# Performance work log

Hardware: AMD Instinct MI355X
Metric: run time of the kernel (lower is better)

## Reference

```python
"""Hybrid decoder trunk: 4 post-norm (DeepNorm) layers with macaron SwiGLU channel mixers.
Even layers: short gated convolution (A) and S5 diagonal state-space (B) as parallel channel groups
sharing one combined input projection and one output projection. Odd layers: DSA-style sparse
attention (C) with a lightweight indexer, top-k key gathering and partial rotary.
Every layer ends by adding a gated per-layer input embedding.

Inputs:  x (BATCH, SEQ, D_MODEL) f32, p (DEPTH, BATCH, SEQ, 256) f32, positions (BATCH, SEQ) int32, weights.
Output:  (BATCH, SEQ, D_MODEL).
"""
import math
import jax, jax.numpy as jnp
from jax import lax
import numpy as np

D_MODEL = 1024
BATCH = 4
SEQ = 8192
DEPTH = 4

D_FF = 2816
PLE_DIM = 256
CONV_WIDTH = 3
CONV_CH = 512
S5_CH = 512
S5_GROUP = 16
S5_GROUPS = S5_CH // S5_GROUP
S5_STATE = 64
AB_IN = 3 * CONV_CH + S5_CH
N_HEADS = 8
HEAD_DIM = 128
N_KV_HEADS = 2
IDX_HEADS = 8
IDX_DIM = 64
TOPK_MAX = 256
Q_BLOCK = 128
C_SIZES = (N_HEADS * HEAD_DIM, N_KV_HEADS * HEAD_DIM, N_KV_HEADS * HEAD_DIM,
           IDX_HEADS * IDX_DIM, IDX_DIM, IDX_HEADS)
C_SPLITS = tuple(int(v) for v in np.cumsum(C_SIZES)[:-1])
C_IN = int(sum(C_SIZES))
ROPE_THETA = 500000.0
ROT_FRAC = 4
LN_EPS = 1e-5
DN_ALPHA = (2 * DEPTH) ** 0.25
DN_BETA = (8 * DEPTH) ** -0.25
N_EVEN = (DEPTH + 1) // 2
N_ODD = DEPTH // 2


def layer_norm(x, g, b):
    xf = x.astype(jnp.float32)
    mu = jnp.mean(xf, axis=-1, keepdims=True)
    var = jnp.mean(jnp.square(xf - mu), axis=-1, keepdims=True)
    return ((xf - mu) * lax.rsqrt(var + LN_EPS) * g.astype(jnp.float32) + b.astype(jnp.float32)).astype(x.dtype)


def swiglu(x, w1, w3, w2):
    return (jax.nn.silu(x @ w1) * (x @ w3)) @ w2


def rope_tables(positions, rot_dim):
    inv = ROPE_THETA ** (-jnp.arange(0, rot_dim, 2, dtype=jnp.float32) / rot_dim)
    ang = positions.astype(jnp.float32)[..., None] * inv
    return jnp.cos(ang), jnp.sin(ang)


def partial_rope(t, cos, sin):
    half = cos.shape[-1]
    r = 2 * half
    tr = t[..., :r].astype(jnp.float32)
    t1, t2 = tr[..., :half], tr[..., half:]
    rot = jnp.concatenate([t1 * cos - t2 * sin, t2 * cos + t1 * sin], axis=-1).astype(t.dtype)
    return jnp.concatenate([rot, t[..., r:]], axis=-1)


def short_conv_mixer(h, gb, gc, conv_w):
    u = gc * h
    L = u.shape[1]
    up = jnp.pad(u, ((0, 0), (CONV_WIDTH - 1, 0), (0, 0)))
    v = sum(conv_w[j] * up[:, j:j + L] for j in range(CONV_WIDTH))
    return gb * v


def s5_mixer(u, lam_re, lam_im, log_dt, b_re, b_im, c_re, c_im, d_skip, w_glu, b_glu):
    f32 = jnp.float32
    Bt, L, _ = u.shape
    uf = u.astype(f32)
    ug = uf.reshape(Bt, L, S5_GROUPS, S5_GROUP)
    lr = jnp.minimum(lam_re.astype(f32), -1e-4)
    li = lam_im.astype(f32)
    dt = jnp.exp(log_dt.astype(f32))[:, None]
    mag = jnp.exp(lr * dt)
    ab_re = mag * jnp.cos(li * dt)
    ab_im = mag * jnp.sin(li * dt)
    nr, ni = ab_re - 1.0, ab_im
    den = lr * lr + li * li
    f_re = (nr * lr + ni * li) / den
    f_im = (ni * lr - nr * li) / den
    br, bi = b_re.astype(f32), b_im.astype(f32)
    bb_re = f_re[..., None] * br - f_im[..., None] * bi
    bb_im = f_re[..., None] * bi + f_im[..., None] * br
    bu_re = jnp.einsum('blgc,gpc->blgp', ug, bb_re)
    bu_im = jnp.einsum('blgc,gpc->blgp', ug, bb_im)
    a_re = jnp.broadcast_to(ab_re, bu_re.shape)
    a_im = jnp.broadcast_to(ab_im, bu_im.shape)

    def combine(e1, e2):
        a1r, a1i, b1r, b1i = e1
        a2r, a2i, b2r, b2i = e2
        return (a2r * a1r - a2i * a1i, a2r * a1i + a2i * a1r,
                a2r * b1r - a2i * b1i + b2r, a2r * b1i + a2i * b1r + b2i)

    _, _, s_re, s_im = lax.associative_scan(combine, (a_re, a_im, bu_re, bu_im), axis=1)
    y = (jnp.einsum('blgp,gcp->blgc', s_re, c_re.astype(f32))
         - jnp.einsum('blgp,gcp->blgc', s_im, c_im.astype(f32)))
    y = y.reshape(Bt, L, S5_CH) + d_skip.astype(f32) * uf
    z = jax.nn.gelu(y)
    out = z * jax.nn.sigmoid(z @ w_glu.astype(f32) + b_glu.astype(f32))
    return out.astype(u.dtype)


def dsa_mixer(proj, cos_a, sin_a, cos_i, sin_i):
    f32 = jnp.float32
    Bt, L, _ = proj.shape
    q, k, v, qi, ki, wi = jnp.split(proj, C_SPLITS, axis=-1)
    q = partial_rope(q.reshape(Bt, L, N_HEADS, HEAD_DIM), cos_a[:, :, None], sin_a[:, :, None])
    k = partial_rope(k.reshape(Bt, L, N_KV_HEADS, HEAD_DIM), cos_a[:, :, None], sin_a[:, :, None])
    v = v.reshape(Bt, L, N_KV_HEADS, HEAD_DIM)
    qi = partial_rope(qi.reshape(Bt, L, IDX_HEADS, IDX_DIM), cos_i[:, :, None], sin_i[:, :, None])
    ki = partial_rope(ki, cos_i, sin_i).astype(f32)
    wi = wi.astype(f32) * (IDX_HEADS ** -0.5 * IDX_DIM ** -0.5)
    topk = min(TOPK_MAX, L // 4)
    nb = L // Q_BLOCK

    def to_blocks(t):
        return jnp.moveaxis(t.reshape(Bt, nb, Q_BLOCK, *t.shape[2:]), 1, 0)

    t_pos = jnp.arange(L, dtype=jnp.int32).reshape(nb, Q_BLOCK)
    key_pos = jnp.arange(L, dtype=jnp.int32)
    bidx = jnp.arange(Bt)[:, None, None]
    rep = N_HEADS // N_KV_HEADS

    def block(args):
        qb, qib, wb, tb = args
        logits = jax.nn.relu(jnp.einsum('bthd,bsd->bths', qib.astype(f32), ki))
        score = jnp.einsum('bths,bth->bts', logits, wb)
        causal = key_pos[None, :] <= tb[:, None]
        score = jnp.where(causal[None], score, -jnp.inf)
        _, idx = lax.top_k(score, topk)
        valid = idx <= tb[None, :, None]
        k_sel = k[bidx, idx]
        v_sel = v[bidx, idx]
        qg = qb.reshape(Bt, Q_BLOCK, N_KV_HEADS, rep, HEAD_DIM)
        s = jnp.einsum('btgrd,btjgd->btgrj', qg, k_sel).astype(f32) * (HEAD_DIM ** -0.5)
        s = jnp.where(valid[:, :, None, None, :], s, -jnp.inf)
        pr = jax.nn.softmax(s, axis=-1)
        o = jnp.einsum('btgrj,btjgd->btgrd', pr.astype(v.dtype), v_sel)
        return o.reshape(Bt, Q_BLOCK, N_HEADS * HEAD_DIM)

    out = lax.map(block, (to_blocks(q), to_blocks(qi), to_blocks(wi), t_pos))
    return jnp.moveaxis(out, 0, 1).reshape(Bt, L, N_HEADS * HEAD_DIM)


def setup_inputs(seed: int = 0) -> dict:
    key = jax.random.key(seed)
    ks = jax.random.split(key, 32)
    f32 = jnp.float32

    def nrm(i, shape, scale):
        return jax.random.normal(ks[i], shape, f32) * scale

    x = nrm(0, (BATCH, SEQ, D_MODEL), 1.0)
    p = nrm(1, (DEPTH, BATCH, SEQ, PLE_DIM), 1.0)
    offs = jax.random.randint(ks[2], (BATCH, 1), 0, 1024, dtype=jnp.int32)
    positions = offs + jnp.arange(SEQ, dtype=jnp.int32)[None, :]
    ln_g = 1.0 + nrm(3, (DEPTH, 3, D_MODEL), 0.02)
    ln_b = nrm(4, (DEPTH, 3, D_MODEL), 0.02)
    ffn_w1 = nrm(5, (DEPTH, 2, D_MODEL, D_FF), D_MODEL ** -0.5)
    ffn_w3 = nrm(6, (DEPTH, 2, D_MODEL, D_FF), D_MODEL ** -0.5)
    ffn_w2 = nrm(7, (DEPTH, 2, D_FF, D_MODEL), D_FF ** -0.5 * DN_BETA)
    ple_w_proj = nrm(8, (DEPTH, PLE_DIM, D_MODEL), PLE_DIM ** -0.5)
    ple_w_gate = nrm(9, (DEPTH, D_MODEL, D_MODEL), D_MODEL ** -0.5)
    ab_w_in = nrm(10, (N_EVEN, D_MODEL, AB_IN), D_MODEL ** -0.5)
    ab_w_out = nrm(11, (N_EVEN, CONV_CH + S5_CH, D_MODEL), (CONV_CH + S5_CH) ** -0.5 * DN_BETA)
    conv_w = nrm(12, (N_EVEN, CONV_WIDTH, CONV_CH), CONV_WIDTH ** -0.5)
    s5_lam_re = -0.5 + nrm(13, (N_EVEN, S5_GROUPS, S5_STATE), 0.01)
    s5_lam_im = (math.pi * jnp.arange(S5_STATE, dtype=f32))[None, None, :] + nrm(14, (N_EVEN, S5_GROUPS, S5_STATE), 0.01)
    s5_log_dt = jax.random.uniform(ks[15], (N_EVEN, S5_GROUPS), f32, math.log(1e-3), math.log(1e-1))
    s5_b_re = nrm(16, (N_EVEN, S5_GROUPS, S5_STATE, S5_GROUP), (2 * S5_GROUP) ** -0.5)
    s5_b_im = nrm(17, (N_EVEN, S5_GROUPS, S5_STATE, S5_GROUP), (2 * S5_GROUP) ** -0.5)
    s5_c_re = nrm(18, (N_EVEN, S5_GROUPS, S5_GROUP, S5_STATE), S5_STATE ** -0.5)
    s5_c_im = nrm(19, (N_EVEN, S5_GROUPS, S5_GROUP, S5_STATE), S5_STATE ** -0.5)
    s5_d = nrm(20, (N_EVEN, S5_CH), 1.0)
    s5_w_glu = nrm(21, (N_EVEN, S5_CH, S5_CH), S5_CH ** -0.5)
    s5_b_glu = nrm(22, (N_EVEN, S5_CH), 0.02)
    c_w_in = nrm(23, (N_ODD, D_MODEL, C_IN), D_MODEL ** -0.5)
    c_w_out = nrm(24, (N_ODD, N_HEADS * HEAD_DIM, D_MODEL), (N_HEADS * HEAD_DIM) ** -0.5 * DN_BETA)
    return {'x': x, 'p': p, 'positions': positions, 'ln_g': ln_g, 'ln_b': ln_b,
            'ffn_w1': ffn_w1, 'ffn_w3': ffn_w3, 'ffn_w2': ffn_w2,
            'ple_w_proj': ple_w_proj, 'ple_w_gate': ple_w_gate,
            'ab_w_in': ab_w_in, 'ab_w_out': ab_w_out, 'conv_w': conv_w,
            's5_lam_re': s5_lam_re, 's5_lam_im': s5_lam_im, 's5_log_dt': s5_log_dt,
            's5_b_re': s5_b_re, 's5_b_im': s5_b_im, 's5_c_re': s5_c_re, 's5_c_im': s5_c_im,
            's5_d': s5_d, 's5_w_glu': s5_w_glu, 's5_b_glu': s5_b_glu,
            'c_w_in': c_w_in, 'c_w_out': c_w_out}


def reference(x, p, positions, ln_g, ln_b, ffn_w1, ffn_w3, ffn_w2, ple_w_proj, ple_w_gate,
              ab_w_in, ab_w_out, conv_w, s5_lam_re, s5_lam_im, s5_log_dt, s5_b_re, s5_b_im,
              s5_c_re, s5_c_im, s5_d, s5_w_glu, s5_b_glu, c_w_in, c_w_out):
    cos_a, sin_a = rope_tables(positions, HEAD_DIM // ROT_FRAC)
    cos_i, sin_i = rope_tables(positions, IDX_DIM // ROT_FRAC)
    h = x
    for i in range(DEPTH):
        h = layer_norm(DN_ALPHA * h + 0.5 * swiglu(h, ffn_w1[i, 0], ffn_w3[i, 0], ffn_w2[i, 0]),
                       ln_g[i, 0], ln_b[i, 0])
        j = i // 2
        if i % 2 == 0:
            proj = h @ ab_w_in[j]
            hc, gb, gc, u = jnp.split(proj, [CONV_CH, 2 * CONV_CH, 3 * CONV_CH], axis=-1)
            ya = short_conv_mixer(hc, gb, gc, conv_w[j])
            yb = s5_mixer(u, s5_lam_re[j], s5_lam_im[j], s5_log_dt[j], s5_b_re[j], s5_b_im[j],
                          s5_c_re[j], s5_c_im[j], s5_d[j], s5_w_glu[j], s5_b_glu[j])
            mix = jnp.concatenate([ya, yb], axis=-1) @ ab_w_out[j]
        else:
            proj = h @ c_w_in[j]
            mix = dsa_mixer(proj, cos_a, sin_a, cos_i, sin_i) @ c_w_out[j]
        h = layer_norm(DN_ALPHA * h + mix, ln_g[i, 1], ln_b[i, 1])
        h = layer_norm(DN_ALPHA * h + 0.5 * swiglu(h, ffn_w1[i, 1], ffn_w3[i, 1], ffn_w2[i, 1]),
                       ln_g[i, 2], ln_b[i, 2])
        h = h + (p[i] @ ple_w_proj[i]) * jax.nn.sigmoid(h @ ple_w_gate[i])
    return h
```

## Files before the change

kernel.hip:

```cpp
#include <hip/hip_runtime.h>
#include <hip/hip_cooperative_groups.h>
#include <cstdio>
namespace cg = cooperative_groups;

#define LAS __attribute__((address_space(3)))
typedef _Float16 h16;
typedef _Float16 h16x8 __attribute__((ext_vector_type(8)));
typedef _Float16 h16x4 __attribute__((ext_vector_type(4)));
typedef _Float16 h16x2 __attribute__((ext_vector_type(2)));
typedef float f32x4 __attribute__((ext_vector_type(4)));
typedef float f32x2 __attribute__((ext_vector_type(2)));

constexpr int NTOK = 32768, DM = 1024, DFF = 2816, SEQ = 8192, NBATCH = 4, DEPTH = 4;
constexpr float DN_ALPHA = 1.6817928305074292f;
constexpr float LN_EPS = 1e-5f;
constexpr int LDS_BYTES = 147456;

constexpr size_t SZ_W13 = (size_t)5632 * 1024 * 2, SZ_W2T = (size_t)1024 * 2816 * 2, SZ_WPT = (size_t)1024 * 256 * 2, SZ_SQ = (size_t)1024 * 1024 * 2;
constexpr size_t SZ_ABIN = (size_t)2048 * 1024 * 2, SZ_WGLU = (size_t)512 * 512 * 2, SZ_CIN = (size_t)2304 * 1024 * 2;
constexpr size_t SZ_W1M = (size_t)32 * 256 * 512 * 2, SZ_M2 = (size_t)32 * 512 * 640 * 2;
constexpr size_t OFF_W13 = 0;
constexpr size_t OFF_W2T = OFF_W13 + 8 * SZ_W13;
constexpr size_t OFF_WPT = OFF_W2T + 8 * SZ_W2T;
constexpr size_t OFF_WGT = OFF_WPT + 4 * SZ_WPT;
// ... 27 lines not shown
    float* out; unsigned char* ws;
};

__device__ __forceinline__ float sigmoidf_(float x) { return __builtin_amdgcn_rcpf(1.f + __expf(-x)); }
__device__ __forceinline__ float gelu_tanh(float x) { const float u = 0.7978845608028654f * (x + 0.044715f * x * x * x); return 0.5f * x * (2.f - 2.f * __builtin_amdgcn_rcpf(1.f + __expf(2.f * u))); }
__device__ __forceinline__ h16x4 cvt4(f32x4 v) { h16x4 r; r.x = (h16)v.x; r.y = (h16)v.y; r.z = (h16)v.z; r.w = (h16)v.w; return r; }
__device__ __forceinline__ float wave_sum(float v) {
#pragma unroll
    for (int o = 1; o < 64; o <<= 1) v += __shfl_xor(v, o);
    return v;
}
__device__ __forceinline__ void rope_sc(float pos, float inv, float& c, float& s) {
    const float ang = pos * inv;
    const double a = (double)ang;
    const double n = __builtin_rint(a * 0.15915494309189535);
    const float r = (float)(a - n * 6.283185307179586);
    s = __sinf(r); c = __cosf(r);
}

constexpr int BM = 256, BK = 64, HALF = 128, HTB = HALF * BK * 2, NXCD = 8, WGM = 8;
__device__ __forceinline__ int lds_byte(int r, int c) { const int st = (r >> 4) * 2 + (c >> 5), rr = r & 15, cc = c & 31, ob = rr * 64 + cc * 2; return st * 1024 + (ob ^ (((ob >> 9) & 1) << 5)); }
__device__ __forceinline__ void stage_rc(int b, int& R, int& C) { const int st = b / 1024, sb = b % 1024, swz = sb ^ (((sb >> 9) & 1) << 5); R = (st >> 1) * 16 + swz / 64; C = (st & 1) * 32 + (swz % 64) / 2; }

struct Unit { int pb, pm, pn; };
struct Gemm { const h16* A; const h16* Bt; int lda, ldb, nM, nN, nB, K; size_t strideA, strideB; };
struct EpiArgs { float* f0; const float* cf0; h16* h0; h16* h1; const h16* ch0; const h16* ch1; const int* pos; float s0; };

__device__ __forceinline__ bool unit_next(const Gemm& g, int i, Unit& u) {
    const int nwg = g.nM * g.nN; const long L = (long)i * gridDim.x + blockIdx.x; if (L >= (long)nwg * g.nB) return false;
    u.pb = (int)(L / nwg); int wgid = (int)(L % nwg);
    { const int q = nwg / NXCD, r = nwg % NXCD, xcd = wgid % NXCD, off = wgid / NXCD; wgid = (xcd < r ? xcd * (q + 1) : r * (q + 1) + (xcd - r) * q) + off; }
    const int nig = WGM * g.nN, gid = wgid / nig, fm = gid * WGM, gsz = (g.nM - fm) < WGM ? (g.nM - fm) : WGM;
    u.pm = fm + ((wgid % nig) % gsz); u.pn = (wgid % nig) / gsz; return true;
}

enum { E_SWIGLU = 0, E_RES = 1, E_PROJ_EVEN = 2, E_S5A = 3, E_S5B = 4, E_GLU = 5, E_PROJ_ODD = 6, E_PP = 7, E_PLE = 8 };

template <int MODE>
__device__ __forceinline__ void epilogue(const f32x4 (&acc)[2][2][4][2], const Unit& u, const EpiArgs& E, int wr, int wc, int fr, int fq) {
    const int row0 = u.pm * BM + wr * 64 + fr, tc0 = wc * 32 + 4 * fq;
    h16* obase = nullptr; int orstride = 0, obstride = 0;
    if constexpr (MODE == E_PROJ_ODD) {
        if (u.pn < 4) { obase = E.h0 + O_Q + u.pn * 256; orstride = 1024; obstride = 128; }
        else if (u.pn < 6) { obase = E.h0 + (u.pn == 4 ? O_KG : O_VG) + (size_t)((u.pm * BM) >> 13) * SEQ * 128; orstride = 128; obstride = SEQ * 128; }
        else if (u.pn < 8) { obase = E.h0 + O_QI + (u.pn - 6) * 256; orstride = 512; obstride = 128; }
        else { obase = E.h0 + O_KI; orstride = 64; obstride = 0; }
    }
#pragma unroll
    for (int ai = 0; ai < 2; ++ai)
#pragma unroll
        for (int m = 0; m < 4; ++m) {
            int row = row0 + ai * HALF + m * 16; asm volatile("" : "+v"(row));
            if constexpr (MODE == E_SWIGLU) {
                h16x8 o8;
#pragma unroll
                for (int bj = 0; bj < 2; ++bj) {
                    const f32x4 a = acc[ai][bj][m][0], b = acc[ai][bj][m][1];
#pragma unroll
                    for (int j = 0; j < 4; ++j) o8[4 * bj + j] = (h16)(a[j] * sigmoidf_(a[j]) * b[j]);
                }
                *(h16x8*)(E.h0 + (size_t)row * DFF + u.pn * 128 + wc * 32 + 8 * fq) = o8;
            } else if constexpr (MODE == E_PROJ_ODD) {
                const float pos = (float)E.pos[row];
                float cs[4], sn[4];
                const bool rot_a = (u.pn <= 4) && (wc == 0);
                const bool rot_i = (u.pn >= 6) && ((u.pn < 8) ? ((wc & 1) == 0) : (wc == 0));
                if (rot_a) {
#pragma unroll
                    for (int j = 0; j < 4; ++j) rope_sc(pos, exp2f(-(float)(4 * fq + j) * (18.931568569324174f / 16.f)), cs[j], sn[j]);
                } else if (rot_i) {
#pragma unroll
                    for (int j = 0; j < 4; ++j) rope_sc(pos, exp2f(-(float)((4 * fq + j) & 7) * (18.931568569324174f / 8.f)), cs[j], sn[j]);
                }
#pragma unroll
                for (int bj = 0; bj < 2; ++bj) {
                    f32x4 v0 = acc[ai][bj][m][0], v1 = acc[ai][bj][m][1];
                    if (rot_a) {
                        f32x4 t0, t1;
#pragma unroll
                        for (int j = 0; j < 4; ++j) { t0[j] = v0[j] * cs[j] - v1[j] * sn[j]; t1[j] = v1[j] * cs[j] + v0[j] * sn[j]; }
                        v0 = t0; v1 = t1;
                    }
                    if (u.pn >= 6) {
                        f32x4 y;
#pragma unroll
                        for (int j = 0; j < 4; ++j) y[j] = __shfl_xor(v0[j], 32);
                        if (rot_i && (u.pn < 8 || bj == 0)) {
#pragma unroll
                            for (int j = 0; j < 4; ++j) v0[j] = (fq < 2) ? (v0[j] * cs[j] - y[j] * sn[j]) : (v0[j] * cs[j] + y[j] * sn[j]);
                        }
                    }
                    if (u.pn == 4 || u.pn == 5) {
                        unsigned char* o8 = (unsigned char*)(E.h0 + (u.pn == 4 ? O_KG : O_VG)) + ((size_t)((row >> 13) * 2 + bj) * SEQ + (row & (SEQ - 1))) * 128 + tc0;
                        int w0 = __builtin_amdgcn_cvt_pk_fp8_f32(v0[0], v0[1], 0, false); w0 = __builtin_amdgcn_cvt_pk_fp8_f32(v0[2], v0[3], w0, true);
                        int w1 = __builtin_amdgcn_cvt_pk_fp8_f32(v1[0], v1[1], 0, false); w1 = __builtin_amdgcn_cvt_pk_fp8_f32(v1[2], v1[3], w1, true);
                        *(int*)o8 = w0; *(int*)(o8 + 16) = w1;
                    } else if (u.pn < 8 || (bj == 0 && wc < 2)) { h16* o = obase + (size_t)row * orstride + bj * obstride + tc0; *(h16x4*)o = cvt4(v0); *(h16x4*)(o + 16) = cvt4(v1); }
                    else if (bj == 0 && wc == 2 && fq < 2) *(h16x4*)(E.h0 + O_WI + (size_t)row * 8 + 4 * fq) = cvt4(v0);
                }
            } else if constexpr (MODE == E_RES || MODE == E_PLE || MODE == E_PP || MODE == E_GLU) {
#pragma unroll
                for (int bj = 0; bj < 2; ++bj) {
                    const int col = u.pn * 256 + bj * 128 + wc * 32 + 8 * fq;
                    const f32x4 v0 = acc[ai][bj][m][0], v1 = acc[ai][bj][m][1];
                    float vv[8] = {v0[0], v0[1], v0[2], v0[3], v1[0], v1[1], v1[2], v1[3]};
                    h16x8 o;
                    if constexpr (MODE == E_RES) {
                        const h16x8 hh = *(const h16x8*)(E.ch0 + (size_t)row * DM + col);
#pragma unroll
                        for (int j = 0; j < 8; ++j) o[j] = (h16)((float)hh[j] * DN_ALPHA + vv[j] * E.s0);
                        *(h16x8*)(E.h0 + (size_t)row * DM + col) = o;
                    } else if constexpr (MODE == E_GLU) {
                        const h16x8 zz = *(const h16x8*)(E.ch0 + (size_t)row * 512 + col); const f32x4 b0 = *(const f32x4*)(E.cf0 + col), b1 = *(const f32x4*)(E.cf0 + col + 4);
                        const float bb[8] = {b0[0], b0[1], b0[2], b0[3], b1[0], b1[1], b1[2], b1[3]};
// ... 115 lines not shown
            G_LDB(B0, 0, 0); G_SCHED; G_LDA(At, 0, 0); G_STAGE(G_SA(1, 1), a1 + hstepA, voffA);
            G_WAIT_L(8); G_BAR; G_WAIT_L(0); G_MMA(0, 0, At, B0); G_BAR; G_SCHED;
            G_LDB(B1, 0, 1); G_STAGE(G_SB(0, 0), b2, voffB);
            G_BAR; G_WAIT_L(0); G_MMA(0, 1, At, B1); G_BAR;
            G_LDA(At, 0, 1); G_STAGE(G_SA(0, 0), a2, voffA);
            G_BAR; G_WAIT_L(0); G_MMA(1, 0, At, B0); G_BAR; G_SCHED;
            G_STAGE(G_SB(0, 1), b2 + hstepB, voffB);
            G_WAIT_V(6); G_BAR; G_MMA(1, 1, At, B1); G_BAR;
            G_LDB(B0, 1, 0); G_SCHED; G_LDA(At, 1, 0); G_STAGE(G_SA(0, 1), a2 + hstepA, voffA);
            G_WAIT_L(8); G_BAR; G_WAIT_L(0); G_MMA(0, 0, At, B0); G_BAR; G_SCHED;
            G_LDB(B1, 1, 1); G_STAGE(G_SB(1, 0), b3, voffB);
            G_BAR; G_WAIT_L(0); G_MMA(0, 1, At, B1); G_BAR;
            G_LDA(At, 1, 1); G_STAGE(G_SA(1, 0), a3, voffA);
            G_BAR; G_WAIT_L(0); G_MMA(1, 0, At, B0); G_BAR; G_SCHED;
            G_STAGE(G_SB(1, 1), b3 + hstepB, voffB);
            G_WAIT_V(6); G_BAR; G_MMA(1, 1, At, B1); G_BAR;
        }
        epilogue<MODE>(acc, cur, E, wr, wc, fr, fq);
        if (!has_next) break;
#pragma unroll
        for (int a = 0; a < 2; ++a)
#pragma unroll
            for (int b = 0; b < 2; ++b)
#pragma unroll
                for (int m = 0; m < 4; ++m)
#pragma unroll
                    for (int n = 0; n < 2; ++n) acc[a][b][m][n] = (f32x4){0.f, 0.f, 0.f, 0.f};
        cur = nxt; cA = nA; cB = nB; ++ui;
    }
    G_WAIT_V(0);
    if (wr == 0) G_BAR;
    G_BAR;
#undef G_SA
#undef G_SB
#undef G_STAGE
#undef G_LDA
#undef G_LDB
#undef G_MMA
#undef G_WAIT_V
#undef G_WAIT_L
#undef G_BAR
#undef G_SCHED
}

__device__ __forceinline__ void tr_tile(const float* src, int N, int ldsrc, h16* dst, int lddst, int mode, int kb, int nb, float* scr) {
    const int t = threadIdx.x, k0 = kb * 64, n0 = nb * 64;
    { const int nl = t & 63, kl0 = t >> 6;
#pragma unroll
      for (int i = 0; i < 8; ++i) { const int kl = kl0 + 8 * i; scr[kl * 65 + nl] = (n0 + nl < N) ? src[(size_t)(k0 + kl) * ldsrc + n0 + nl] : 0.f; } }
    __syncthreads();
    { const int kp = t & 31, nl0 = t >> 5;
#pragma unroll
      for (int i = 0; i < 4; ++i) { const int nl = nl0 + 16 * i, n = n0 + nl;
          const int row = mode == 0 ? n : ((n >> 7) * 256 + ((n >> 2) & 1) * 128 + ((n >> 5) & 3) * 32 + (mode == 2 ? 16 : 0) + ((n >> 3) & 3) * 4 + (n & 3));
          h16x2 v; v.x = (h16)scr[(2 * kp) * 65 + nl]; v.y = (h16)scr[(2 * kp + 1) * 65 + nl];
          *(h16x2*)(dst + (size_t)row * lddst + k0 + 2 * kp) = v; } }
    __syncthreads();
}

__device__ __forceinline__ void prep_transposes(const Params& P, float* scr) {
    unsigned char* ws = P.ws;
    constexpr int T_FFN = 704, N_FFN = 24 * T_FFN, T_PP = 64, T_SQ = 256, T_ABIN = 512, T_GLU = 64, T_CIN = 576;
    constexpr int TOTAL = N_FFN + 4 * T_PP + 4 * T_SQ + 2 * T_ABIN + 2 * T_SQ + 2 * T_GLU + 2 * T_CIN + 2 * T_SQ;
    constexpr int T1 = 12160;
    const int nb2 = (int)gridDim.x > 64 ? (int)gridDim.x - 64 : (int)gridDim.x;
    for (int it0 = blockIdx.x; ; ) {
        int it;
        if (it0 < T1) { it = it0; it0 += gridDim.x; if (it0 >= T1) it0 = (blockIdx.x >= 64 || gridDim.x <= 64) ? T1 + ((int)blockIdx.x >= 64 ? (int)blockIdx.x - 64 : (int)blockIdx.x) : TOTAL; }
        else { it = it0; it0 += nb2; }
        if (it >= TOTAL) break;
        int r = it;
        if (r < N_FFN) { const int mtx = r / T_FFN, tl = r % T_FFN, which = mtx / 8, li = mtx % 8;
            if (which == 0) tr_tile(P.w1 + (size_t)li * 1024 * 2816, 2816, 2816, (h16*)(ws + OFF_W13 + li * SZ_W13), 1024, 1, tl / 44, tl % 44, scr);
            else if (which == 1) tr_tile(P.w3 + (size_t)li * 1024 * 2816, 2816, 2816, (h16*)(ws + OFF_W13 + li * SZ_W13), 1024, 2, tl / 44, tl % 44, scr);
            else tr_tile(P.w2 + (size_t)li * 2816 * 1024, 1024, 1024, (h16*)(ws + OFF_W2T + li * SZ_W2T), 2816, 0, tl / 16, tl % 16, scr);
            continue; } r -= N_FFN;
        if (r < 4 * T_PP) { const int i = r / T_PP, tl = r % T_PP; tr_tile(P.plep + (size_t)i * 256 * 1024, 1024, 1024, (h16*)(ws + OFF_WPT + i * SZ_WPT), 256, 0, tl / 16, tl % 16, scr); continue; } r -= 4 * T_PP;
        if (r < 4 * T_SQ) { const int i = r / T_SQ, tl = r % T_SQ; tr_tile(P.pleg + (size_t)i * 1024 * 1024, 1024, 1024, (h16*)(ws + OFF_WGT + i * SZ_SQ), 1024, 0, tl / 16, tl % 16, scr); continue; } r -= 4 * T_SQ;
        if (r < 2 * T_ABIN) { const int i = r / T_ABIN, tl = r % T_ABIN; tr_tile(P.abin + (size_t)i * 1024 * 2048, 2048, 2048, (h16*)(ws + OFF_ABIN + i * SZ_ABIN), 1024, 0, tl / 32, tl % 32, scr); continue; } r -= 2 * T_ABIN;
        if (r < 2 * T_SQ) { const int i = r / T_SQ, tl = r % T_SQ; tr_tile(P.about + (size_t)i * 1024 * 1024, 1024, 1024, (h16*)(ws + OFF_ABOUT + i * SZ_SQ), 1024, 0, tl / 16, tl % 16, scr); continue; } r -= 2 * T_SQ;
        if (r < 2 * T_GLU) { const int i = r / T_GLU, tl = r % T_GLU; tr_tile(P.wglu + (size_t)i * 512 * 512, 512, 512, (h16*)(ws + OFF_WGLU + i * SZ_WGLU), 512, 0, tl / 8, tl % 8, scr); continue; } r -= 2 * T_GLU;
        if (r < 2 * T_CIN) { const int i = r / T_CIN, tl = r % T_CIN; tr_tile(P.cin + (size_t)i * 1024 * 2120, 2120, 2120, (h16*)(ws + OFF_CIN + i * SZ_CIN), 1024, 0, tl / 36, tl % 36, scr); continue; } r -= 2 * T_CIN;
        { const int i = r / T_SQ, tl = r % T_SQ; tr_tile(P.cout + (size_t)i * 1024 * 1024, 1024, 1024, (h16*)(ws + OFF_COUT + i * SZ_SQ), 1024, 0, tl / 16, tl % 16, scr); }
    }
}

__device__ __forceinline__ void s5_build(const Params& P, int j, int g, float* L) {
    float* abr = L;
    float* abi = L + 2112;
    float* bbr = L + 4224;
    float* bbi = L + 5248;
    float* ccr = L + 6272;
    float* cci = L + 7296;
    float* fre = L + 8320;
    float* fim = L + 8384;
    float* Kt = L + 8448;
    const int tid = threadIdx.x, jg = j * 32 + g;
    if (tid < 64) {
        const int p = tid;
        const float lr = fminf(P.lamre[jg * 64 + p], -1e-4f), li = P.lamim[jg * 64 + p], dt = expf(P.logdt[jg]);
        const float mag = expf(lr * dt), are = mag * cosf(li * dt), aim = mag * sinf(li * dt);
        const float nr = are - 1.f, ni = aim, den = lr * lr + li * li;
        fre[p] = (nr * lr + ni * li) / den; fim[p] = (ni * lr - nr * li) / den;
        float pr = 1.f, pi = 0.f;
        for (int d = 0; d <= 32; ++d) { abr[d * 64 + p] = pr; abi[d * 64 + p] = pi; const float t = pr * are - pi * aim; pi = pr * aim + pi * are; pr = t; }
    }
    __syncthreads();
// ... 52 lines not shown
        h16x8 w[4][2];
#pragma unroll
        for (int r = 0; r < 4; ++r)
#pragma unroll
            for (int j = 0; j < 2; ++j) w[r][j] = *(const h16x8*)(Y16 + (size_t)(row0 + r) * DM + 8 * lane + 512 * j);
#pragma unroll
        for (int r = 0; r < 4; ++r) {
            h16* yr = Y16 + (size_t)(row0 + r) * DM + 8 * lane; f32x4 v[4]; float s = 0.f;
#pragma unroll
            for (int j = 0; j < 2; ++j) {
                v[2 * j] = (f32x4){(float)w[r][j][0], (float)w[r][j][1], (float)w[r][j][2], (float)w[r][j][3]}; v[2 * j + 1] = (f32x4){(float)w[r][j][4], (float)w[r][j][5], (float)w[r][j][6], (float)w[r][j][7]}; }
#pragma unroll
            for (int j = 0; j < 4; ++j) s += (v[j].x + v[j].y) + (v[j].z + v[j].w);
            const float mean = wave_sum(s) * (1.f / DM); float s2 = 0.f;
#pragma unroll
            for (int j = 0; j < 4; ++j) { v[j] = v[j] - mean; s2 += (v[j].x * v[j].x + v[j].y * v[j].y) + (v[j].z * v[j].z + v[j].w * v[j].w); }
            const float rstd = 1.f / sqrtf(wave_sum(s2) * (1.f / DM) + LN_EPS);
#pragma unroll
            for (int j = 0; j < 2; ++j) { const f32x4 o0 = v[2 * j] * rstd * gv[2 * j] + bv[2 * j], o1 = v[2 * j + 1] * rstd * gv[2 * j + 1] + bv[2 * j + 1]; h16x8 o;
                o[0] = (h16)o0.x; o[1] = (h16)o0.y; o[2] = (h16)o0.z; o[3] = (h16)o0.w; o[4] = (h16)o1.x; o[5] = (h16)o1.y; o[6] = (h16)o1.z; o[7] = (h16)o1.w;
                *(h16x8*)(yr + 512 * j) = o; }
        }
    }
}

__device__ __forceinline__ void cvt_pass(const float* src, h16* dst, size_t n, float* dup) {
    for (size_t i = ((size_t)blockIdx.x * 512 + threadIdx.x) * 8; i < n; i += (size_t)gridDim.x * 512 * 8) {
        const f32x4 a = *(const f32x4*)(src + i), b = *(const f32x4*)(src + i + 4);
        h16x8 o; o[0] = (h16)a.x; o[1] = (h16)a.y; o[2] = (h16)a.z; o[3] = (h16)a.w; o[4] = (h16)b.x; o[5] = (h16)b.y; o[6] = (h16)b.z; o[7] = (h16)b.w;
        *(h16x8*)(dst + i) = o;
        if (dup) { *(f32x4*)(dup + i) = a; *(f32x4*)(dup + i + 4) = b; }
    }
}

__device__ __forceinline__ void conv_pass(const h16* PE, const float* cw, h16* MIXA) {
    for (size_t i = (size_t)blockIdx.x * 512 + threadIdx.x; i < (size_t)NTOK * 64; i += (size_t)gridDim.x * 512) {
        const int row = (int)(i >> 6), c = (int)(i & 63) * 8, l = row & (SEQ - 1);
        const h16* pr = PE + (size_t)row * 1536 + c;
        const h16x8 h0 = *(const h16x8*)pr, gb = *(const h16x8*)(pr + 512), g0 = *(const h16x8*)(pr + 1024);
        h16x8 h1, g1, h2, g2;
        if (l >= 1) { h1 = *(const h16x8*)(pr - 1536); g1 = *(const h16x8*)(pr - 1536 + 1024); }
        if (l >= 2) { h2 = *(const h16x8*)(pr - 3072); g2 = *(const h16x8*)(pr - 3072 + 1024); }
        h16x8 o;
#pragma unroll
        for (int e = 0; e < 8; ++e) {
            float v = cw[1024 + c + e] * ((float)g0[e] * (float)h0[e]);
            if (l >= 1) v += cw[512 + c + e] * ((float)g1[e] * (float)h1[e]);
            if (l >= 2) v += cw[c + e] * ((float)g2[e] * (float)h2[e]);
            o[e] = (h16)((float)gb[e] * v);
        }
        *(h16x8*)(MIXA + (size_t)row * DM + c) = o;
    }
}
__device__ __forceinline__ void carry_pass(const float* SLOC, h16* UG, const float* A32) {
    int tid_ = threadIdx.x; asm volatile("" : "+v"(tid_));
    const int gid = blockIdx.x * 512 + tid_;
    if (gid >= NBATCH * 32 * 64) return;
    const int p = gid & 63, g = (gid >> 6) & 31, b = gid >> 11;
    const f32x2 a = *(const f32x2*)(A32 + ((size_t)g * 64 + p) * 2);
    float sr = 0.f, si = 0.f;
    const size_t row0 = (size_t)g * 1024 + b * 256;
    for (int c0 = 0; c0 < 256; c0 += 8) {
        float xr[8], xi[8];
#pragma unroll
        for (int k = 0; k < 8; ++k) { xr[k] = SLOC[(row0 + c0 + k) * 128 + p]; xi[k] = SLOC[(row0 + c0 + k) * 128 + 64 + p]; }
#pragma unroll
        for (int k = 0; k < 8; ++k) {
            h16* ur = UG + (row0 + c0 + k) * 640 + 512 + p; ur[0] = (h16)(sr * 1024.f); ur[64] = (h16)(si * 1024.f);
            const float t = a.x * sr - a.y * si + xr[k]; si = a.x * si + a.y * sr + xi[k]; sr = t;
        }
    }
}

#define XB_TMO      128
#define XB_XCNT(j)  (256  + 64 * (j))
#define XB_XSUB(j)  (1280 + 64 * (j))
#define XB_XGEN(j)  (2304 + 64 * (j))
#define XB_TOP      3328
#define XB_TOPGEN   3392
#define XCD_BAR_WORDS 3456
#define XB_SPIN_CAP (1u << 22)
__device__ __forceinline__ unsigned xb_ld(unsigned* p)              { return __hip_atomic_load(p, __ATOMIC_RELAXED, __HIP_MEMORY_SCOPE_AGENT); }
__device__ __forceinline__ unsigned xb_add(unsigned* p, unsigned v) { return __hip_atomic_fetch_add(p, v, __ATOMIC_RELAXED, __HIP_MEMORY_SCOPE_AGENT); }
__device__ __forceinline__ unsigned xb_xcc_id() { return (unsigned)__builtin_amdgcn_s_getreg((3 << 11) | 20) & 0xFu; }
#define XB_SPIN(cond, bar) do { unsigned _sp = 0; while (cond) { __builtin_amdgcn_s_sleep(1); \
    if ((++_sp & 255u) == 0u) { if (xb_ld(&(bar)[XB_TMO])) break; if (_sp > XB_SPIN_CAP) { atomicAdd(&(bar)[XB_TMO], 1u); break; } } } } while (0)
__device__ __forceinline__ void xcd_barrier_complete(unsigned* bar, unsigned x, unsigned& nloc, unsigned& nx) {
    const unsigned G = gridDim.x;
    unsigned sum, cnt, mine, sp = 0u;
    for (;;) {
        sum = 0u; cnt = 0u; mine = 0u;
#pragma unroll
        for (unsigned j = 0; j < 16; ++j) { const unsigned c = xb_ld(&bar[XB_XCNT(j)]); sum += c; cnt += (c > 0u) ? 1u : 0u; mine = (j == x) ? c : mine; }
        if (sum == G) break;
        __builtin_amdgcn_s_sleep(1);
        if ((++sp & 255u) == 0u) { if (xb_ld(&bar[XB_TMO])) break; if (sp > XB_SPIN_CAP) { atomicAdd(&bar[XB_TMO], 1u); break; } }
    }
    nloc = mine > 0u ? mine : 1u; nx = cnt > 0u ? cnt : 1u;
}
__device__ __forceinline__ void xcd_barrier(unsigned* bar, volatile LAS unsigned* st) {
    asm volatile("s_waitcnt vmcnt(0)" ::: "memory");
    __syncthreads();
    if (threadIdx.x == 0) {
        const unsigned x = xb_xcc_id();
        __builtin_amdgcn_s_waitcnt(0);
        unsigned nloc = st[0], nx = st[1];
        if (nloc == 0u) { xcd_barrier_complete(bar, x, nloc, nx); st[0] = nloc; st[1] = nx; }
        const unsigned old = xb_add(&bar[XB_XSUB(x)], 1u);
        const unsigned gen = old / nloc;
        if (old + 1u == (gen + 1u) * nloc) {
            __builtin_amdgcn_fence(__ATOMIC_RELEASE, "agent");
            asm volatile("s_waitcnt vmcnt(0)" ::: "memory");
            const unsigned og = xb_add(&bar[XB_TOP], 1u);
            const unsigned tg = og / nx;
            if (og + 1u == (tg + 1u) * nx) xb_add(&bar[XB_TOPGEN], 1u);
            else XB_SPIN(xb_ld(&bar[XB_TOPGEN]) == tg, bar);
            __builtin_amdgcn_fence(__ATOMIC_ACQUIRE, "agent");
            xb_add(&bar[XB_XGEN(x)], 1u);
            asm volatile("s_waitcnt vmcnt(0)" ::: "memory");
        } else {
            XB_SPIN(xb_ld(&bar[XB_XGEN(x)]) == gen, bar);
            __builtin_amdgcn_fence(__ATOMIC_ACQUIRE, "agent");
            asm volatile("s_waitcnt vmcnt(0)" ::: "memory");
        }
// ... 263 lines not shown
            asm volatile("s_waitcnt lgkmcnt(0)" ::: "memory");
            const int r8 = lane >> 3, c8 = lane & 7;
            const unsigned char* vbase8 = (const unsigned char*)(PROJ + O_VG) + (size_t)(b * 2 + g) * SEQ * 128 + 16 * c8;
            f32x2 oa2[4][8];
#pragma unroll
            for (int h = 0; h < 4; ++h)
#pragma unroll
                for (int d = 0; d < 8; ++d) oa2[h][d] = (f32x2){0.f, 0.f};
            for (int s0 = 0; s0 < nsel; s0 += 128) {
                uint4 vv[16];
#pragma unroll
                for (int e = 0; e < 16; ++e) { const int slot = s0 + 8 * e + r8; const int idx = (int)sel[qq * 256 + (slot < nsel ? slot : nsel - 1)];
                    vv[e] = *(const uint4*)(vbase8 + (size_t)idx * 128); }
                __builtin_amdgcn_sched_barrier(0);
#pragma unroll
                for (int e = 0; e < 16; ++e) { const int slot = s0 + 8 * e + r8;
                    if ((e & 3) == 0) __builtin_amdgcn_sched_barrier(0);
                    const f32x4 pp = *(const f32x4*)(Pl + ((size_t)wid * 256 + slot) * 4);
                    const f32x2 p0 = (f32x2){pp.x, pp.x}, p1 = (f32x2){pp.y, pp.y}, p2 = (f32x2){pp.z, pp.z}, p3 = (f32x2){pp.w, pp.w};
                    const unsigned wds[4] = {vv[e].x, vv[e].y, vv[e].z, vv[e].w};
#pragma unroll
                    for (int w = 0; w < 4; ++w) {
                        const f32x2 lo = __builtin_amdgcn_cvt_pk_f32_fp8((int)wds[w], false), hi = __builtin_amdgcn_cvt_pk_f32_fp8((int)wds[w], true);
                        oa2[0][2 * w] = __builtin_elementwise_fma(lo, p0, oa2[0][2 * w]); oa2[0][2 * w + 1] = __builtin_elementwise_fma(hi, p0, oa2[0][2 * w + 1]);
                        oa2[1][2 * w] = __builtin_elementwise_fma(lo, p1, oa2[1][2 * w]); oa2[1][2 * w + 1] = __builtin_elementwise_fma(hi, p1, oa2[1][2 * w + 1]);
                        oa2[2][2 * w] = __builtin_elementwise_fma(lo, p2, oa2[2][2 * w]); oa2[2][2 * w + 1] = __builtin_elementwise_fma(hi, p2, oa2[2][2 * w + 1]);
                        oa2[3][2 * w] = __builtin_elementwise_fma(lo, p3, oa2[3][2 * w]); oa2[3][2 * w + 1] = __builtin_elementwise_fma(hi, p3, oa2[3][2 * w + 1]); }
                }
            }
#pragma unroll
            for (int h = 0; h < 4; ++h)
#pragma unroll
                for (int d = 0; d < 8; ++d) { f32x2 v = oa2[h][d];
                    v.x += __shfl_xor(v.x, 8); v.y += __shfl_xor(v.y, 8); v.x += __shfl_xor(v.x, 16); v.y += __shfl_xor(v.y, 16); v.x += __shfl_xor(v.x, 32); v.y += __shfl_xor(v.y, 32); oa2[h][d] = v; }
            if (r8 == 0) {
                h16* orow = MIXA + (size_t)tokq * DM + (g * 4) * 128 + 16 * c8;
#pragma unroll
                for (int h = 0; h < 4; ++h) { h16x8 w0, w1;
#pragma unroll
                    for (int d = 0; d < 4; ++d) { w0[2 * d] = (h16)oa2[h][d].x; w0[2 * d + 1] = (h16)oa2[h][d].y; w1[2 * d] = (h16)oa2[h][4 + d].x; w1[2 * d + 1] = (h16)oa2[h][4 + d].y; }
                    *(h16x8*)(orow + h * 128) = w0; *(h16x8*)(orow + h * 128 + 8) = w1; }
            }
            asm volatile("s_waitcnt lgkmcnt(0)" ::: "memory");
        }
    }
}

__device__ __forceinline__ Gemm mk_gemm(const h16* A, int lda, const h16* Bt, int ldb, int M, int N, int K, int nB = 1, size_t sA = 0, size_t sB = 0) {
    Gemm g; g.A = A; g.Bt = Bt; g.lda = lda; g.ldb = ldb; g.nM = M / 256; g.nN = N / 256; g.nB = nB; g.K = K; g.strideA = sA; g.strideB = sB; return g;
}

__device__ __forceinline__ int opaque(int v) { asm volatile("" : "+v"(v)); return v; }
enum { K_FUP0 = 0, K_FDN0, K_LN0, K_MIE, K_S5A, K_CARRY, K_S5B, K_GLU, K_MO, K_LN1, K_FUP1, K_FDN1, K_LN2, K_PLE, K_MIO, K_DSA };
constexpr unsigned long long tbl_even() { const int k[14] = {K_FUP0, K_FDN0, K_LN0, K_MIE, K_S5A, K_CARRY, K_S5B, K_GLU, K_MO, K_LN1, K_FUP1, K_FDN1, K_LN2, K_PLE}; unsigned long long r = 0; for (int i = 0; i < 14; ++i) r |= (unsigned long long)k[i] << (4 * i); return r; }
constexpr unsigned long long tbl_odd() { const int k[12] = {K_FUP0, K_FDN0, K_LN0, K_MIO, K_DSA, K_CARRY  , K_MO, K_LN1, K_FUP1, K_FDN1, K_LN2, K_PLE}; unsigned long long r = 0; for (int i = 0; i < 12; ++i) r |= (unsigned long long)k[i] << (4 * i); return r; }

__global__ void __launch_bounds__(512, 2) fwd_megakernel(Params P) {
    extern __shared__ __attribute__((aligned(16))) unsigned char shm[];
    cg::grid_group grid = cg::this_grid();
    LAS unsigned char* lds = (LAS unsigned char*)shm;
    volatile LAS unsigned* xbst = (volatile LAS unsigned*)(lds + LDS_BYTES - 16);
    if (threadIdx.x == 0) { const unsigned x_ = xb_xcc_id(); xbst[0] = 0u; xbst[1] = 0u; xbst[2] = xb_add(&((unsigned*)(P.ws + OFF_BAR))[XB_XCNT(x_)], 1u); xbst[3] = x_; }
    __syncthreads();

    if (blockIdx.x < 64) s5_build(P, blockIdx.x >> 5, blockIdx.x & 31, (float*)shm);
    prep_transposes(P, (float*)shm);
    cvt_pass(P.x, (h16*)(P.ws + OFF_MIXA), (size_t)NTOK * DM, nullptr);
    grid.sync();

    for (int i = 0; i < DEPTH; ++i) {
        const bool even = (i & 1) == 0; const int nst = even ? 14 : 12; const unsigned long long tbl = even ? tbl_even() : tbl_odd();
        for (int st = 0; st < nst; ++st) {
            const int kind = (int)((tbl >> (4 * st)) & 15ull), j = i >> 1;
            unsigned long long ka_ = (unsigned long long)__builtin_amdgcn_kernarg_segment_ptr(); asm volatile("" : "+s"(ka_));
            const __attribute__((address_space(4))) Params* PK = (const __attribute__((address_space(4))) Params*)ka_;
            unsigned char* ws = PK->ws;
            float* H = PK->out;
            h16* H16 = (h16*)(ws + OFF_H16);
            h16* MIXA = (h16*)(ws + OFF_MIXA);
            h16* R1 = (h16*)(ws + OFF_R1);
            h16* UG = (h16*)(ws + OFF_R1 + R1_UG);
            float* SLOC = (float*)(ws + OFF_R1 + R1_SLOC);
            h16* Z = (h16*)(ws + OFF_R1 + R1_Z);
            h16* P16 = (h16*)(ws + OFF_P16);
            EpiArgs E{};
            switch (kind) {
            case K_FUP0: case K_FUP1: {
                const int li = i * 2 + (kind == K_FUP1 ? 1 : 0);
                E.h0 = R1;
                gemm_phase<E_SWIGLU>(lds, mk_gemm(kind == K_FUP0 ? MIXA : H16, DM, (const h16*)(ws + OFF_W13 + li * SZ_W13), DM, NTOK, 5632, DM), E);
            } break;
            case K_FDN0: case K_FDN1: case K_MO: {
                E.ch0 = (kind == K_FDN0) ? MIXA : H16; E.h0 = H16;
                if (kind == K_MO) { E.s0 = 1.f;
                    gemm_phase<E_RES>(lds, mk_gemm(MIXA, DM, (const h16*)(ws + (even ? OFF_ABOUT : OFF_COUT) + j * SZ_SQ), DM, NTOK, DM, DM), E);
                } else { const int li = i * 2 + (kind == K_FDN1 ? 1 : 0); E.s0 = 0.5f;
                    gemm_phase<E_RES>(lds, mk_gemm(R1, DFF, (const h16*)(ws + OFF_W2T + li * SZ_W2T), DFF, NTOK, DM, DFF), E); }
            } break;
            case K_LN0: case K_LN1: case K_LN2: {
                const int idx = i * 3 + (kind == K_LN0 ? 0 : (kind == K_LN1 ? 1 : 2));
                ln_pass(H16, PK->ln_g + (size_t)idx * DM, PK->ln_b + (size_t)idx * DM);
                if (kind == K_LN1) cvt_pass(PK->p + (size_t)i * NTOK * 256, P16, (size_t)NTOK * 256, nullptr);
                if (kind == K_LN2) { E.h0 = R1;
                    gemm_phase<E_PP>(lds, mk_gemm(P16, 256, (const h16*)(ws + OFF_WPT + i * SZ_WPT), 256, NTOK, DM, 256), E); }
            } break;
            case K_MIE: {
                E.h0 = R1; E.h1 = UG;
                gemm_phase<E_PROJ_EVEN>(lds, mk_gemm(H16, DM, (const h16*)(ws + OFF_ABIN + j * SZ_ABIN), DM, NTOK, 2048, DM), E);
            } break;
            case K_S5A: {
                E.f0 = SLOC;
                gemm_phase<E_S5A>(lds, mk_gemm(UG, 640, (const h16*)(ws + OFF_W1M + j * SZ_W1M), 512, 1024, 256, 512, 32, (size_t)1024 * 640, (size_t)256 * 512), E);
                conv_pass(R1, PK->convw + (size_t)j * 1536, MIXA);
            } break;
            case K_CARRY:
                if (even) carry_pass(SLOC, UG, (const float*)(ws + OFF_A32) + (size_t)j * 32 * 64 * 2);
                else dsa_attend(R1, (const unsigned short*)(ws + OFF_R1 + R1_IDX), (const int*)(ws + OFF_R1 + R1_CNT), MIXA, shm, (unsigned*)(ws + OFF_BAR), xbst[3], xbst[2]);
                break;
            case K_S5B: {
                E.ch0 = UG; E.cf0 = PK->s5d + (size_t)j * 512; E.h0 = Z;
                gemm_phase<E_S5B>(lds, mk_gemm(UG, 640, (const h16*)(ws + OFF_M2 + j * SZ_M2), 640, 1024, 512, 640, 32, (size_t)1024 * 640, (size_t)512 * 640), E);
            } break;
            case K_GLU: {
                E.ch0 = Z; E.cf0 = PK->bglu + (size_t)j * 512; E.h0 = MIXA;
                gemm_phase<E_GLU>(lds, mk_gemm(Z, 512, (const h16*)(ws + OFF_WGLU + j * SZ_WGLU), 512, NTOK, 512, 512), E);
            } break;
            case K_MIO: {
                E.h0 = R1; E.pos = PK->pos;
                gemm_phase<E_PROJ_ODD>(lds, mk_gemm(H16, DM, (const h16*)(ws + OFF_CIN + j * SZ_CIN), DM, NTOK, 2304, DM), E);
            } break;
            case K_DSA: dsa_select(R1, (unsigned short*)(ws + OFF_R1 + R1_IDX), (int*)(ws + OFF_R1 + R1_CNT), shm, (unsigned*)(ws + OFF_BAR), xbst[3], xbst[2]); break;
            case K_PLE: {
                E.f0 = (i == DEPTH - 1) ? H : nullptr; E.ch0 = R1; E.ch1 = H16; E.h0 = MIXA;
                gemm_phase<E_PLE>(lds, mk_gemm(H16, DM, (const h16*)(ws + OFF_WGT + i * SZ_SQ), DM, NTOK, DM, DM), E);
            } break;
            }
            xcd_barrier((unsigned*)(ws + OFF_BAR), xbst);
        }
    }
}

extern "C" void kernel_launch(void* const* d_in, const int* in_sizes, int n_in, void* d_out, int out_size, void* d_ws, size_t ws_size, hipStream_t stream) {
    static int grid_blocks = 0;
    if (grid_blocks == 0) {
        if (n_in != 25 || out_size != NTOK * DM || ws_size < WS_END) { fprintf(stderr, "kernel_launch: unexpected shapes (n_in %d, out %d, ws %zu, need %zu)\n", n_in, out_size, ws_size, (size_t)WS_END); grid_blocks = -1; return; }
        int dev = 0, cus = 0, per_cu = 0;
        hipGetDevice(&dev);
        hipDeviceGetAttribute(&cus, hipDeviceAttributeMultiprocessorCount, dev);
        if (hipFuncSetAttribute((const void*)fwd_megakernel, hipFuncAttributeMaxDynamicSharedMemorySize, LDS_BYTES) != hipSuccess) { fprintf(stderr, "kernel_launch: hipFuncSetAttribute failed\n"); grid_blocks = -1; return; }
        if (hipOccupancyMaxActiveBlocksPerMultiprocessor(&per_cu, (const void*)fwd_megakernel, 512, LDS_BYTES) != hipSuccess || per_cu < 1) { fprintf(stderr, "kernel_launch: occupancy query says %d\n", per_cu); per_cu = 1; }
        (void)hipGetLastError();
        grid_blocks = cus * per_cu;
    }
    if (grid_blocks < 0) return;
    Params p{};
    p.x = (const float*)d_in[0]; p.p = (const float*)d_in[1]; p.pos = (const int*)d_in[2];
    p.ln_g = (const float*)d_in[3]; p.ln_b = (const float*)d_in[4]; p.w1 = (const float*)d_in[5]; p.w3 = (const float*)d_in[6]; p.w2 = (const float*)d_in[7];
    p.plep = (const float*)d_in[8]; p.pleg = (const float*)d_in[9]; p.abin = (const float*)d_in[10]; p.about = (const float*)d_in[11]; p.convw = (const float*)d_in[12];
    p.lamre = (const float*)d_in[13]; p.lamim = (const float*)d_in[14]; p.logdt = (const float*)d_in[15]; p.bre = (const float*)d_in[16]; p.bim = (const float*)d_in[17];
    p.cre = (const float*)d_in[18]; p.cim = (const float*)d_in[19]; p.s5d = (const float*)d_in[20]; p.wglu = (const float*)d_in[21]; p.bglu = (const float*)d_in[22];
    p.cin = (const float*)d_in[23]; p.cout = (const float*)d_in[24];
    p.out = (float*)d_out; p.ws = (unsigned char*)d_ws;
    if (hipMemsetAsync((char*)d_ws + OFF_BAR, 0, 16384, stream) != hipSuccess) { fprintf(stderr, "kernel_launch: memset of barrier words failed\n"); return; }
    void* args[] = {&p};
    hipError_t e = hipLaunchCooperativeKernel((const void*)fwd_megakernel, dim3(grid_blocks), dim3(512), args, LDS_BYTES, stream);
    if (e != hipSuccess) fprintf(stderr, "cooperative launch failed: %s (grid %d)\n", hipGetErrorString(e), grid_blocks);
}
```

Baseline: 9.970 ms.

## Parallelize S5 carry scan per block and fold it into S5A phase

The S5 carry recurrence, previously run by one thread per (batch, group, state) walking all 256 chunks serially, becomes a per-block unit. Eight thread segments each scan 32 chunks, then combine through a small LDS prefix pass using powers of the decay factor. The carry is merged into the S5A stage, which drops one megakernel stage and its grid-wide barrier. The SwiGLU epilogue now writes 4-wide half stores, and the W13 transpose row permutation is simplified to match. The risk is that the carry reads state chunks written by other blocks' GEMM units without an intervening grid sync.

```diff
diff --git a/kernel.hip b/kernel.hip
--- a/kernel.hip
+++ b/kernel.hip
@@ -103,14 +103,14 @@
         for (int m = 0; m < 4; ++m) {
             int row = row0 + ai * HALF + m * 16; asm volatile("" : "+v"(row));
             if constexpr (MODE == E_SWIGLU) {
-                h16x8 o8;
 #pragma unroll
                 for (int bj = 0; bj < 2; ++bj) {
-                    const f32x4 a = acc[ai][bj][m][0], b = acc[ai][bj][m][1];
-#pragma unroll
-                    for (int j = 0; j < 4; ++j) o8[4 * bj + j] = (h16)(a[j] * sigmoidf_(a[j]) * b[j]);
+                    const f32x4 a = acc[ai][bj][m][0], b = acc[ai][bj][m][1]; f32x4 o;
+#pragma unroll
+                    for (int j = 0; j < 4; ++j) o[j] = a[j] * sigmoidf_(a[j]) * b[j];
+                    const int hc = u.pn * 128 + bj * 64 + wc * 16 + 4 * fq;
+                    *(h16x4*)(E.h0 + (size_t)row * DFF + hc) = cvt4(o);
                 }
-                *(h16x8*)(E.h0 + (size_t)row * DFF + u.pn * 128 + wc * 32 + 8 * fq) = o8;
             } else if constexpr (MODE == E_PROJ_ODD) {
                 const float pos = (float)E.pos[row];
                 float cs[4], sn[4];
@@ -332,7 +332,7 @@
     { const int kp = t & 31, nl0 = t >> 5;
 #pragma unroll
       for (int i = 0; i < 4; ++i) { const int nl = nl0 + 16 * i, n = n0 + nl;
-          const int row = mode == 0 ? n : ((n >> 7) * 256 + ((n >> 2) & 1) * 128 + ((n >> 5) & 3) * 32 + (mode == 2 ? 16 : 0) + ((n >> 3) & 3) * 4 + (n & 3));
+          const int row = mode == 0 ? n : ((n >> 4) * 32 + (mode == 2 ? 16 : 0) + (n & 15));
           h16x2 v; v.x = (h16)scr[(2 * kp) * 65 + nl]; v.y = (h16)scr[(2 * kp + 1) * 65 + nl];
           *(h16x2*)(dst + (size_t)row * lddst + k0 + 2 * kp) = v; } }
     __syncthreads();
@@ -491,24 +491,45 @@
         *(h16x8*)(MIXA + (size_t)row * DM + c) = o;
     }
 }
-__device__ __forceinline__ void carry_pass(const float* SLOC, h16* UG, const float* A32) {
+__device__ __forceinline__ void carry_unit(const float* SLOC, h16* UG, const float* A32, unsigned char* shm, int b, int g) {
     int tid_ = threadIdx.x; asm volatile("" : "+v"(tid_));
-    const int gid = blockIdx.x * 512 + tid_;
-    if (gid >= NBATCH * 32 * 64) return;
-    const int p = gid & 63, g = (gid >> 6) & 31, b = gid >> 11;
+    const int p = tid_ & 63, seg = tid_ >> 6;
+    f32x2* segE = (f32x2*)shm;
+    f32x2* segS = (f32x2*)(shm + 4096);
     const f32x2 a = *(const f32x2*)(A32 + ((size_t)g * 64 + p) * 2);
+    const size_t row0 = (size_t)g * 1024 + b * 256 + seg * 32;
     float sr = 0.f, si = 0.f;
-    const size_t row0 = (size_t)g * 1024 + b * 256;
-    for (int c0 = 0; c0 < 256; c0 += 8) {
-        float xr[8], xi[8];
-#pragma unroll
-        for (int k = 0; k < 8; ++k) { xr[k] = SLOC[(row0 + c0 + k) * 128 + p]; xi[k] = SLOC[(row0 + c0 + k) * 128 + 64 + p]; }
-#pragma unroll
-        for (int k = 0; k < 8; ++k) {
-            h16* ur = UG + (row0 + c0 + k) * 640 + 512 + p; ur[0] = (h16)(sr * 1024.f); ur[64] = (h16)(si * 1024.f);
+    for (int k0 = 0; k0 < 32; k0 += 4) {
+        float xr[4], xi[4];
+#pragma unroll
+        for (int k = 0; k < 4; ++k) { xr[k] = SLOC[(row0 + k0 + k) * 128 + p]; xi[k] = SLOC[(row0 + k0 + k) * 128 + 64 + p]; }
+#pragma unroll
+        for (int k = 0; k < 4; ++k) { const float t = a.x * sr - a.y * si + xr[k]; si = a.x * si + a.y * sr + xi[k]; sr = t; }
+    }
+    { f32x2 e; e.x = sr; e.y = si; segE[seg * 64 + p] = e; }
+    __syncthreads();
+    if (seg == 0) {
+        float mr = a.x, mi = a.y;
+#pragma unroll
+        for (int q = 0; q < 5; ++q) { const float t = mr * mr - mi * mi; mi = 2.f * mr * mi; mr = t; }
+        float cr = 0.f, ci = 0.f;
+#pragma unroll
+        for (int s = 0; s < 8; ++s) { f32x2 st; st.x = cr; st.y = ci; segS[s * 64 + p] = st; const f32x2 e = segE[s * 64 + p];
+            const float t = mr * cr - mi * ci + e.x; ci = mr * ci + mi * cr + e.y; cr = t; }
+    }
+    __syncthreads();
+    { const f32x2 st = segS[seg * 64 + p]; sr = st.x; si = st.y; }
+    for (int k0 = 0; k0 < 32; k0 += 4) {
+        float xr[4], xi[4];
+#pragma unroll
+        for (int k = 0; k < 4; ++k) { xr[k] = SLOC[(row0 + k0 + k) * 128 + p]; xi[k] = SLOC[(row0 + k0 + k) * 128 + 64 + p]; }
+#pragma unroll
+        for (int k = 0; k < 4; ++k) {
+            h16* ur = UG + (row0 + k0 + k) * 640 + 512 + p; ur[0] = (h16)(sr * 1024.f); ur[64] = (h16)(si * 1024.f);
             const float t = a.x * sr - a.y * si + xr[k]; si = a.x * si + a.y * sr + xi[k]; sr = t;
         }
     }
+    __syncthreads();
 }
 
 #define XB_TMO      128
@@ -878,7 +899,7 @@
 
 __device__ __forceinline__ int opaque(int v) { asm volatile("" : "+v"(v)); return v; }
 enum { K_FUP0 = 0, K_FDN0, K_LN0, K_MIE, K_S5A, K_CARRY, K_S5B, K_GLU, K_MO, K_LN1, K_FUP1, K_FDN1, K_LN2, K_PLE, K_MIO, K_DSA };
-constexpr unsigned long long tbl_even() { const int k[14] = {K_FUP0, K_FDN0, K_LN0, K_MIE, K_S5A, K_CARRY, K_S5B, K_GLU, K_MO, K_LN1, K_FUP1, K_FDN1, K_LN2, K_PLE}; unsigned long long r = 0; for (int i = 0; i < 14; ++i) r |= (unsigned long long)k[i] << (4 * i); return r; }
+constexpr unsigned long long tbl_even() { const int k[13] = {K_FUP0, K_FDN0, K_LN0, K_MIE, K_S5A, K_S5B, K_GLU, K_MO, K_LN1, K_FUP1, K_FDN1, K_LN2, K_PLE}; unsigned long long r = 0; for (int i = 0; i < 13; ++i) r |= (unsigned long long)k[i] << (4 * i); return r; }
 constexpr unsigned long long tbl_odd() { const int k[12] = {K_FUP0, K_FDN0, K_LN0, K_MIO, K_DSA, K_CARRY  , K_MO, K_LN1, K_FUP1, K_FDN1, K_LN2, K_PLE}; unsigned long long r = 0; for (int i = 0; i < 12; ++i) r |= (unsigned long long)k[i] << (4 * i); return r; }
 
 __global__ void __launch_bounds__(512, 2) fwd_megakernel(Params P) {
@@ -895,7 +916,7 @@
     grid.sync();
 
     for (int i = 0; i < DEPTH; ++i) {
-        const bool even = (i & 1) == 0; const int nst = even ? 14 : 12; const unsigned long long tbl = even ? tbl_even() : tbl_odd();
+        const bool even = (i & 1) == 0; const int nst = even ? 13 : 12; const unsigned long long tbl = even ? tbl_even() : tbl_odd();
         for (int st = 0; st < nst; ++st) {
             const int kind = (int)((tbl >> (4 * st)) & 15ull), j = i >> 1;
             unsigned long long ka_ = (unsigned long long)__builtin_amdgcn_kernarg_segment_ptr(); asm volatile("" : "+s"(ka_));
@@ -937,11 +958,11 @@
             case K_S5A: {
                 E.f0 = SLOC;
                 gemm_phase<E_S5A>(lds, mk_gemm(UG, 640, (const h16*)(ws + OFF_W1M + j * SZ_W1M), 512, 1024, 256, 512, 32, (size_t)1024 * 640, (size_t)256 * 512), E);
+                for (int L = blockIdx.x; L < NBATCH * 32; L += gridDim.x) { __syncthreads(); carry_unit(SLOC, UG, (const float*)(ws + OFF_A32) + (size_t)j * 32 * 64 * 2, shm, L & 3, L >> 2); }
                 conv_pass(R1, PK->convw + (size_t)j * 1536, MIXA);
             } break;
             case K_CARRY:
-                if (even) carry_pass(SLOC, UG, (const float*)(ws + OFF_A32) + (size_t)j * 32 * 64 * 2);
-                else dsa_attend(R1, (const unsigned short*)(ws + OFF_R1 + R1_IDX), (const int*)(ws + OFF_R1 + R1_CNT), MIXA, shm, (unsigned*)(ws + OFF_BAR), xbst[3], xbst[2]);
+                dsa_attend(R1, (const unsigned short*)(ws + OFF_R1 + R1_IDX), (const int*)(ws + OFF_R1 + R1_CNT), MIXA, shm, (unsigned*)(ws + OFF_BAR), xbst[3], xbst[2]);
                 break;
             case K_S5B: {
                 E.ch0 = UG; E.cf0 = PK->s5d + (size_t)j * 512; E.h0 = Z;
```

New measurement: 9.924 ms. No clear change (-0.5%).
